# Performance work log

Measured on AMD Instinct MI355X. Metric: run time of the kernel, lower is better.

Reference implementation:

```python
import numpy as np
import jax, jax.numpy as jnp
from jax import lax

D_MODEL = 1024
BATCH = 8
SEQ = 2048
DEPTH = 2

N_MIXERS = 4
MIX_W = D_MODEL // N_MIXERS
HEAD_DIM = 64
N_Q_HEADS = MIX_W // HEAD_DIM
N_KV_HEADS = 2
Q_PER_KV = N_Q_HEADS // N_KV_HEADS
KV_W = N_KV_HEADS * HEAD_DIM
GMLP_GROUPS = 4
GMLP_CHUNK = 128
CMP_LEN = 32
CMP_STRIDE = 16
CMP_HIDDEN = 128
SEL_BLOCK = 64
SEL_TOPK = 8
N_LOCAL_BLOCKS = 2
WINDOW = 512
Q_BLOCK = 128
CONF_KERNEL = 31
SCONV_KERNEL = 3
D_FF = 4 * D_MODEL
NSA_GATE_W = N_Q_HEADS * 3
IN_WIDTHS = (MIX_W, MIX_W, MIX_W, KV_W, KV_W, KV_W, KV_W, KV_W, KV_W, NSA_GATE_W, MIX_W, MIX_W, MIX_W, MIX_W, MIX_W)
IN_COLS = sum(IN_WIDTHS)
NEG_INF = -1e30


def _rms(x, g, eps=1e-6):
    xf = x.astype(jnp.float32)
    y = xf * lax.rsqrt(jnp.mean(xf * xf, axis=-1, keepdims=True) + eps)
    return (y * g.astype(jnp.float32)).astype(x.dtype)


def _layernorm(x, g, b, eps=1e-5):
    xf = x.astype(jnp.float32)
    mu = jnp.mean(xf, axis=-1, keepdims=True)
    var = jnp.mean(jnp.square(xf - mu), axis=-1, keepdims=True)
    return ((xf - mu) * lax.rsqrt(var + eps) * g.astype(jnp.float32) + b.astype(jnp.float32)).astype(x.dtype)


def _causal_depthwise_conv(x, w):
    k = w.shape[0]
    return lax.conv_general_dilated(x, w[:, None, :].astype(x.dtype), window_strides=(1,),
                                    padding=[(k - 1, 0)], dimension_numbers=('NWC', 'WIO', 'NWC'),
                                    feature_group_count=x.shape[-1])


def _gmlp_spatial_gate(u, v, ln_g, ln_b, ws, bs):
    B, S, _ = v.shape
    nc = S // GMLP_CHUNK
    v = _layernorm(v, ln_g, ln_b).reshape(B, nc, GMLP_CHUNK, GMLP_GROUPS, MIX_W // GMLP_GROUPS)
    mask = np.tril(np.ones((GMLP_CHUNK, GMLP_CHUNK), dtype=bool))
    wsm = jnp.where(mask, ws, 0).astype(v.dtype)
    mixed = jnp.einsum('gts,bnsgc->bntgc', wsm, v) + bs.T[None, None, :, :, None].astype(v.dtype)
    return u * mixed.reshape(B, S, MIX_W)


def _overlap_matrix(n_cmp, n_sel):
    cs = np.arange(n_cmp) * CMP_STRIDE
    ce = cs + CMP_LEN
    ss = np.arange(n_sel) * SEL_BLOCK
    se = ss + SEL_BLOCK
    return ((cs[:, None] < se[None, :]) & (ce[:, None] > ss[None, :])).astype(np.float32)


def _nsa(q, kc, vc, ks, vs, kw, vw, gate_logits, q_g, k_g, cmp_pe, cmp_w1, cmp_w2):
    B, S, _ = q.shape
    T = Q_BLOCK
    nqb = S // T
    pos = jnp.arange(S)
    scale = HEAD_DIM ** -0.5
    heads = lambda t: t.reshape(B, S, N_KV_HEADS, HEAD_DIM)
    q = _rms(q.reshape(B, S, N_KV_HEADS, Q_PER_KV, HEAD_DIM), q_g)

    n_cmp = (S - CMP_LEN) // CMP_STRIDE + 1
    cmp_idx = np.arange(n_cmp)[:, None] * CMP_STRIDE + np.arange(CMP_LEN)[None, :]

    def compress(t, pe, w1, w2):
        blk = jnp.take(heads(t), cmp_idx, axis=1) + pe[None, None, :, None, :]
        blk = jnp.swapaxes(blk, 2, 3).reshape(B, n_cmp, N_KV_HEADS, CMP_LEN * HEAD_DIM)
        hid = jax.nn.gelu(jnp.einsum('bnhf,fe->bnhe', blk, w1))
        return jnp.einsum('bnhe,ed->bnhd', hid, w2)

    k_cmp = _rms(compress(kc, cmp_pe[0], cmp_w1[0], cmp_w2[0]), k_g[0])
    v_cmp = compress(vc, cmp_pe[1], cmp_w1[1], cmp_w2[1])
    cmp_valid = cmp_idx[:, -1][None, :] <= np.arange(S)[:, None]
    s = jnp.einsum('bshgd,bnhd->bhgsn', q, k_cmp).astype(jnp.float32) * scale
    p_cmp = jnp.where(cmp_valid, jax.nn.softmax(jnp.where(cmp_valid, s, NEG_INF), axis=-1), 0.0)
    o_cmp = jnp.einsum('bhgsn,bnhd->bshgd', p_cmp.astype(v_cmp.dtype), v_cmp)

    n_sel = S // SEL_BLOCK
    k_top = min(SEL_TOPK, n_sel)
    p_slc = jnp.einsum('bhgsn,nj->bhsj', p_cmp, jnp.asarray(_overlap_matrix(n_cmp, n_sel)))
    blk = np.arange(n_sel)[None, :]
    cur = (np.arange(S) // SEL_BLOCK)[:, None]
    forced = (blk == 0) | ((cur - blk >= 0) & (cur - blk < N_LOCAL_BLOCKS))
    causal = blk <= cur
    score = jnp.where(forced, jnp.inf, jnp.where(causal, p_slc, -jnp.inf))
    sel_idx = lax.top_k(score, k_top)[1]

    ks_h = jnp.swapaxes(_rms(heads(ks), k_g[1]), 1, 2)
    vs_h = jnp.swapaxes(heads(vs), 1, 2)
    gather = jax.vmap(jax.vmap(lambda a, i: a[i]))
    tok_off = jnp.arange(SEL_BLOCK)

    def sel_block(args):
        qb, ib, pb = args
        tok = (ib[..., None] * SEL_BLOCK + tok_off).reshape(B, N_KV_HEADS, T, k_top * SEL_BLOCK)
        flat = tok.reshape(B, N_KV_HEADS, -1)
        kg = gather(ks_h, flat).reshape(B, N_KV_HEADS, T, k_top * SEL_BLOCK, HEAD_DIM)
        vg = gather(vs_h, flat).reshape(B, N_KV_HEADS, T, k_top * SEL_BLOCK, HEAD_DIM)
        sb = jnp.einsum('bthgd,bhtkd->bhgtk', qb, kg).astype(jnp.float32) * scale
        m = (tok <= pb[:, None])[:, :, None]
        pr = jax.nn.softmax(jnp.where(m, sb, NEG_INF), axis=-1).astype(vg.dtype)
        return jnp.einsum('bhgtk,bhtkd->bthgd', pr, vg)

    q_blocks = jnp.moveaxis(q.reshape(B, nqb, T, N_KV_HEADS, Q_PER_KV, HEAD_DIM), 1, 0)
    i_blocks = jnp.moveaxis(sel_idx.reshape(B, N_KV_HEADS, nqb, T, k_top), 2, 0)
    p_blocks = pos.reshape(nqb, T)
    o_sel = jnp.moveaxis(lax.map(sel_block, (q_blocks, i_blocks, p_blocks)), 0, 1)
    o_sel = o_sel.reshape(B, S, N_KV_HEADS, Q_PER_KV, HEAD_DIM)

    kw_h = _rms(heads(kw), k_g[2])
    vw_h = heads(vw)
    win_idx = np.arange(nqb)[:, None] * T + np.arange(WINDOW + T)[None, :]
    kpos = (win_idx - WINDOW)[:, None, :]
    qpos = np.arange(S).reshape(nqb, T)[:, :, None]
    wmask = (kpos <= qpos) & (kpos > qpos - WINDOW) & (kpos >= 0)
    pad = ((0, 0), (WINDOW, 0), (0, 0), (0, 0))
    kb = jnp.take(jnp.pad(kw_h, pad), win_idx, axis=1)
    vb = jnp.take(jnp.pad(vw_h, pad), win_idx, axis=1)
    qb = q.reshape(B, nqb, T, N_KV_HEADS, Q_PER_KV, HEAD_DIM)
    sw = jnp.einsum('bnthgd,bnmhd->bnhgtm', qb, kb).astype(jnp.float32) * scale
    pw = jax.nn.softmax(jnp.where(wmask[:, None, None], sw, NEG_INF), axis=-1).astype(vb.dtype)
    o_win = jnp.einsum('bnhgtm,bnmhd->bnthgd', pw, vb).reshape(B, S, N_KV_HEADS, Q_PER_KV, HEAD_DIM)

    g = jax.nn.sigmoid(gate_logits.reshape(B, S, N_KV_HEADS, Q_PER_KV, 3))
    o = g[..., 0:1] * o_cmp + g[..., 1:2] * o_sel + g[..., 2:3] * o_win
    return o.reshape(B, S, MIX_W)


def setup_inputs(seed: int = 0) -> dict:
    key = jax.random.key(seed)
    ks = jax.random.split(key, 26)
    L = DEPTH
    nrm = lambda k, shape, sc: jax.random.normal(k, shape, jnp.float32) * sc
    res_sc = (2.0 * DEPTH) ** -0.5
    return {
        "x": nrm(ks[0], (BATCH, SEQ, D_MODEL), 1.0),
        "norm1_g": 1.0 + nrm(ks[1], (L, D_MODEL), 0.02),
        "w_in": nrm(ks[2], (L, D_MODEL, IN_COLS), D_MODEL ** -0.5),
        "gmlp_ln_g": 1.0 + nrm(ks[3], (L, MIX_W), 0.02),
        "gmlp_ln_b": nrm(ks[4], (L, MIX_W), 0.02),
        "gmlp_ws": nrm(ks[5], (L, GMLP_GROUPS, GMLP_CHUNK, GMLP_CHUNK), GMLP_CHUNK ** -0.5),
        "gmlp_bs": 1.0 + nrm(ks[6], (L, GMLP_GROUPS, GMLP_CHUNK), 0.02),
        "nsa_q_norm_g": 1.0 + nrm(ks[7], (L, HEAD_DIM), 0.02),
        "nsa_k_norm_g": 1.0 + nrm(ks[8], (L, 3, HEAD_DIM), 0.02),
        "nsa_cmp_pe": nrm(ks[9], (L, 2, CMP_LEN, HEAD_DIM), 0.02),
        "nsa_cmp_w1": nrm(ks[10], (L, 2, CMP_LEN * HEAD_DIM, CMP_HIDDEN), (CMP_LEN * HEAD_DIM) ** -0.5),
        "nsa_cmp_w2": nrm(ks[11], (L, 2, CMP_HIDDEN, HEAD_DIM), CMP_HIDDEN ** -0.5),
        "conf_conv_w": nrm(ks[12], (L, CONF_KERNEL, MIX_W), CONF_KERNEL ** -0.5),
        "conf_conv_b": nrm(ks[13], (L, MIX_W), 0.02),
        "conf_ln_g": 1.0 + nrm(ks[14], (L, MIX_W), 0.02),
        "conf_ln_b": nrm(ks[15], (L, MIX_W), 0.02),
        "sconv_w": nrm(ks[16], (L, SCONV_KERNEL, MIX_W), SCONV_KERNEL ** -0.5),
        "w_branch": nrm(ks[17], (L, N_MIXERS, MIX_W, D_MODEL), MIX_W ** -0.5),
        "w_gate": nrm(ks[18], (L, D_MODEL, N_MIXERS * D_MODEL), D_MODEL ** -0.5),
        "b_gate": nrm(ks[19], (L, N_MIXERS * D_MODEL), 0.02),
        "w_out": nrm(ks[20], (L, D_MODEL, D_MODEL), D_MODEL ** -0.5 * res_sc),
        "norm2_g": 1.0 + nrm(ks[21], (L, D_MODEL), 0.02),
        "w_mlp1": nrm(ks[22], (L, D_MODEL, D_FF), D_MODEL ** -0.5),
        "w_mlp2": nrm(ks[23], (L, D_FF, D_MODEL), D_FF ** -0.5 * res_sc),
    }


def reference(x, norm1_g, w_in, gmlp_ln_g, gmlp_ln_b, gmlp_ws, gmlp_bs, nsa_q_norm_g, nsa_k_norm_g,
              nsa_cmp_pe, nsa_cmp_w1, nsa_cmp_w2, conf_conv_w, conf_conv_b, conf_ln_g, conf_ln_b,
              sconv_w, w_branch, w_gate, b_gate, w_out, norm2_g, w_mlp1, w_mlp2):
    B, S, D = x.shape
    split_points = np.cumsum(IN_WIDTHS)[:-1].tolist()
    for l in range(DEPTH):
        xn = _rms(x, norm1_g[l])
        (gu, gv, q, kc, vc, ks_, vs_, kw, vw, ng, ca, cb, sB, sC, sh) = jnp.split(
            jnp.einsum('bsd,de->bse', xn, w_in[l]), split_points, axis=-1)
        y_a = _gmlp_spatial_gate(jax.nn.gelu(gu), jax.nn.gelu(gv), gmlp_ln_g[l], gmlp_ln_b[l], gmlp_ws[l], gmlp_bs[l])
        y_b = _nsa(q, kc, vc, ks_, vs_, kw, vw, ng, nsa_q_norm_g[l], nsa_k_norm_g[l],
                   nsa_cmp_pe[l], nsa_cmp_w1[l], nsa_cmp_w2[l])
        z = ca * jax.nn.sigmoid(cb)
        z = _causal_depthwise_conv(z, conf_conv_w[l]) + conf_conv_b[l]
        y_c = jax.nn.silu(_layernorm(z, conf_ln_g[l], conf_ln_b[l]))
        y_d = sB * _causal_depthwise_conv(sC * sh, sconv_w[l])
        ys = jnp.stack([y_a, y_b, y_c, y_d], axis=2)
        proj = jnp.einsum('bsnc,ncd->bsnd', ys, w_branch[l])
        gates = jax.nn.sigmoid(jnp.einsum('bsd,de->bse', xn, w_gate[l]) + b_gate[l]).reshape(B, S, N_MIXERS, D)
        mixed = jnp.sum(gates * proj, axis=2)
        x = x + jnp.einsum('bsd,de->bse', mixed, w_out[l])
        hn = _rms(x, norm2_g[l])
        hid = jnp.square(jax.nn.relu(jnp.einsum('bsd,df->bsf', hn, w_mlp1[l])))
        x = x + jnp.einsum('bsf,fd->bsd', hid, w_mlp2[l])
    return x
```

## Files before the change

kernel.hip:

```cpp
#include <hip/hip_runtime.h>
#include <hip/hip_cooperative_groups.h>
#include <cstdio>
namespace cg = cooperative_groups;

#ifndef MULTI_LAUNCH
#define MULTI_LAUNCH 0
#endif

#define DEVI __device__ __forceinline__
typedef unsigned short bfu;
using bf16x8 = __attribute__((ext_vector_type(8))) short;
using bf16x4 = __attribute__((ext_vector_type(4))) short;
using f32x4  = __attribute__((ext_vector_type(4))) float;

constexpr int NTOK = 16384, SEQ = 2048;
constexpr int LDP = 3072;
constexpr int C_GU = 0, C_GV = 256, C_Q = 512, C_KC = 768, C_VC = 896, C_KS = 1024, C_VS = 1152, C_KW = 1280,
              C_VW = 1408, C_CA = 1536, C_CB = 1792, C_SB = 2048, C_SC = 2304, C_SH = 2560, C_NG = 2816;
constexpr int LDS_HALF = 73728;
constexpr int LDS_BYTES = 2 * LDS_HALF;
constexpr int LDX = 1088;
constexpr int LDH = 4160;
constexpr int LDBR = 320;
constexpr int LS = 72;
// ... 169 lines not shown
    ra3_##S = *(const uint4*)(Ac + 3 * strA + (size_t)(KT) * 128 + voffA);      \
    rb0_##S = *(const uint4*)(Bc + (size_t)(KT) * 128 + voffB);                 \
    rb1_##S = *(const uint4*)(Bc + strB + (size_t)(KT) * 128 + voffB);          \
  } while (0)
#define L_STORE(S, AW, BW)                                                  \
  do {                                                                      \
    *(uint4*)((AW) + ((tid) >> 3) * LS8 + wsw) = ra0_##S;          \
    *(uint4*)((AW) + ((tid + 512) >> 3) * LS8 + wsw) = ra1_##S;    \
    *(uint4*)((AW) + ((tid + 1024) >> 3) * LS8 + wsw) = ra2_##S;   \
    *(uint4*)((AW) + ((tid + 1536) >> 3) * LS8 + wsw) = ra3_##S;   \
    *(uint4*)((BW) + ((tid) >> 3) * LS8 + wsw) = rb0_##S;          \
    *(uint4*)((BW) + ((tid + 512) >> 3) * LS8 + wsw) = rb1_##S;    \
  } while (0)
#define COMPUTE(BUF)                                                                                              \
  do {                                                                                                            \
    const bfu* Ab = As + (BUF) * 256 * LS8;                                                                       \
    const bfu* Bb = Bs + (BUF) * 128 * LS8;                                                                       \
    _Pragma("unroll") for (int ks = 0; ks < 2; ++ks) {                                                            \
      bf16x8 tf[4];                                                                                               \
      _Pragma("unroll") for (int mi = 0; mi < 4; ++mi)                                                            \
        tf[mi] = *(const bf16x8*)(Ab + (wm * 64 + mi * 16 + fr) * LS8 + (((ks * 4 + fq) ^ rsw) * 8));                         \
      if constexpr (PF2) {                                                                                        \
        bf16x8 wf[4];                                                                                             \
        _Pragma("unroll") for (int ni = 0; ni < 4; ++ni)                                                          \
          wf[ni] = *(const bf16x8*)(Bb + (wn * 64 + ni * 16 + fr) * LS8 + (((ks * 4 + fq) ^ rsw) * 8));                       \
        _Pragma("unroll") for (int ni = 0; ni < 4; ++ni)                                                          \
          _Pragma("unroll") for (int mi = 0; mi < 4; ++mi)                                                        \
            acc[ni][mi] = __builtin_amdgcn_mfma_f32_16x16x32_bf16(wf[ni], tf[mi], acc[ni][mi], 0, 0, 0);          \
      } else {                                                                                                    \
        _Pragma("unroll") for (int ni = 0; ni < 4; ++ni) {                                                        \
          bf16x8 wf1 = *(const bf16x8*)(Bb + (wn * 64 + ni * 16 + fr) * LS8 + (((ks * 4 + fq) ^ rsw) * 8));                   \
          _Pragma("unroll") for (int mi = 0; mi < 4; ++mi)                                                        \
            acc[ni][mi] = __builtin_amdgcn_mfma_f32_16x16x32_bf16(wf1, tf[mi], acc[ni][mi], 0, 0, 0);             \
          __builtin_amdgcn_sched_barrier(0);                                                                      \
        }                                                                                                         \
      }                                                                                                           \
    }                                                                                                             \
  } while (0)
  if constexpr (PF2) {
    G_LOAD(0, 0);
    if (nkt > 1) G_LOAD(1, 1);
    L_STORE(0, As, Bs);
    __syncthreads();
#pragma unroll 1
    for (int kt = 0; kt < nkt; kt += 2) {
      if (kt + 2 < nkt) G_LOAD(0, kt + 2);
      COMPUTE(0);
      if (kt + 1 < nkt) L_STORE(1, As + 256 * LS8, Bs + 128 * LS8);
      __syncthreads();
      if (kt + 1 < nkt) {
        if (kt + 3 < nkt) G_LOAD(1, kt + 3);
        COMPUTE(1);
        if (kt + 2 < nkt) L_STORE(0, As, Bs);
        __syncthreads();
      }
    }
  } else {
    G_LOAD(0, 0);
    L_STORE(0, As, Bs);
    __syncthreads();
#pragma unroll 1
    for (int kt = 0; kt < nkt; ++kt) {
      const int buf = kt & 1;
      const bool more = kt + 1 < nkt;
      if (more) G_LOAD(0, kt + 1);
      COMPUTE(buf);
      if (more) L_STORE(0, As + (buf ^ 1) * 256 * LS8, Bs + (buf ^ 1) * 128 * LS8);
      __syncthreads();
    }
  }
#undef G_LOAD
#undef L_STORE
#undef COMPUTE
}

#define RAW_BARRIER() do { asm volatile("s_waitcnt lgkmcnt(0)" ::: "memory"); __builtin_amdgcn_s_barrier(); } while (0)
DEVI void glds16(const char* g, char* l) {
  __builtin_amdgcn_global_load_lds((const unsigned*)g, (__attribute__((address_space(3))) unsigned*)l, 16, 0, 0);
}
struct GUnit { const bfu* A; const bfu* B; int lda, ldb, nkt; };
struct GRing { int st, st2; };

template <bool WIDE>
DEVI void gemm8s(f32x4 (&acc)[4][4], const GUnit& cur, const GUnit& nxt, bool has_next, bool first, GRing& rg, bfu* lds) {
  constexpr int STGB = 384 * 128;
  const int tid = get_tid512(), lane = tid & 63, wid = tid >> 6, wm = wid >> 1, wn = wid & 1;
  const int fr = lane & 15, fq = lane >> 4;
  const int rsw = fr >> 1;
  const int lc = (tid & 7) ^ ((tid >> 4) & 7);
  const int rr = tid >> 3;
  const int lc8 = lc * 8;
  char* lbase = (char*)lds + __builtin_amdgcn_readfirstlane(wid) * 1024;
  const int nkt = cur.nkt;
#define ISSUE(AC, BC, SA, SB, VA, VB, KT, ST)                                      \
  do {                                                                             \
    char* sb = lbase + (ST) * STGB;                                                \
    const size_t ko = (size_t)(KT) * 128;                                          \
    glds16((AC) + ko + (VA), sb);                                                  \
    glds16((AC) + (SA) + ko + (VA), sb + 8192);                                    \
    glds16((AC) + 2 * (SA) + ko + (VA), sb + 16384);                               \
    glds16((AC) + 3 * (SA) + ko + (VA), sb + 24576);                               \
    glds16((BC) + ko + (VB), sb + 32768);                                          \
    glds16((BC) + (SB) + ko + (VB), sb + 40960);                                   \
  } while (0)
  const char* Acc = (const char*)cur.A;
  const char* Bcc = (const char*)cur.B;
  const size_t sAc = (size_t)64 * cur.lda * 2, sBc = (size_t)64 * cur.ldb * 2;
  const char* Acn = (const char*)nxt.A;
  const char* Bcn = (const char*)nxt.B;
  const size_t sAn = (size_t)64 * nxt.lda * 2, sBn = (size_t)64 * nxt.ldb * 2;
  if (first) {
    asm volatile("s_waitcnt vmcnt(0)" ::: "memory");
    const unsigned v0A = (unsigned)((rr * cur.lda + lc8) * 2), v0B = (unsigned)((rr * cur.ldb + lc8) * 2);
    ISSUE(Acc, Bcc, sAc, sBc, v0A, v0B, 0, rg.st);
    ISSUE(Acc, Bcc, sAc, sBc, v0A, v0B, 1, (rg.st == 2) ? 0 : rg.st + 1);
  }
  int st = rg.st, st2 = rg.st2;
  const int grp = WIDE ? 0 : __builtin_amdgcn_readfirstlane(wid >> 2);
  if (grp == 0) {
#pragma unroll 1
  for (int kt = 0; kt < nkt; ++kt) {
    if (kt == 0 && !first) asm volatile("s_waitcnt vmcnt(0)" ::: "memory");
    else asm volatile("s_waitcnt vmcnt(6)" ::: "memory");
    RAW_BARRIER();
    const bool own = (kt + 2 < nkt);
    const bool fromn = !own && has_next;
    const int tk = own ? kt + 2 : (fromn ? kt + 2 - nkt : nkt - 1);
    const char* Ai = fromn ? Acn : Acc;
    const char* Bi = fromn ? Bcn : Bcc;
    const size_t sAi = fromn ? sAn : sAc, sBi = fromn ? sBn : sBc;
    const int ldai_ = fromn ? nxt.lda : cur.lda, ldbi_ = fromn ? nxt.ldb : cur.ldb;
    const unsigned vAi = (unsigned)((rr * ldai_ + lc8) * 2), vBi = (unsigned)((rr * ldbi_ + lc8) * 2);
    const bfu* Ab = (const bfu*)((const char*)lds + st * STGB);
    const bfu* Bb = Ab + 256 * 64;
    bf16x8 tf[2][4], wf[2][4];
#pragma unroll
    for (int ks = 0; ks < 2; ++ks) {
#pragma unroll
      for (int mi = 0; mi < 4; ++mi) tf[ks][mi] = *(const bf16x8*)(Ab + (wm * 64 + mi * 16 + fr) * 64 + (((ks * 4 + fq) ^ rsw) * 8));
#pragma unroll
      for (int ni = 0; ni < 4; ++ni) wf[ks][ni] = *(const bf16x8*)(Bb + (wn * 64 + ni * 16 + fr) * 64 + (((ks * 4 + fq) ^ rsw) * 8));
    }
    ISSUE(Ai, Bi, sAi, sBi, vAi, vBi, tk, st2);
#pragma unroll
    for (int ks = 0; ks < 2; ++ks)
#pragma unroll
      for (int ni = 0; ni < 4; ++ni)
#pragma unroll
        for (int mi = 0; mi < 4; ++mi)
          acc[ni][mi] = __builtin_amdgcn_mfma_f32_16x16x32_bf16(wf[ks][ni], tf[ks][mi], acc[ni][mi], 0, 0, 0);
    if constexpr (WIDE) {
      __builtin_amdgcn_sched_group_barrier(0x100, 8, 0);
#pragma unroll
      for (int i = 0; i < 6; ++i) {
        __builtin_amdgcn_sched_group_barrier(0x008, 2, 0);
        __builtin_amdgcn_sched_group_barrier(0x020, 1, 0);
      }
#pragma unroll
      for (int i = 0; i < 4; ++i) {
        __builtin_amdgcn_sched_group_barrier(0x008, 1, 0);
        __builtin_amdgcn_sched_group_barrier(0x100, 2, 0);
      }
      __builtin_amdgcn_sched_group_barrier(0x008, 16, 0);
    }
    st = (st == 2) ? 0 : st + 1;
    st2 = (st2 == 2) ? 0 : st2 + 1;
  }
  } else {
    bf16x8 ctf[4], cwf[4];
#pragma unroll
    for (int i = 0; i < 4; ++i) { ctf[i] = bf16x8{0, 0, 0, 0, 0, 0, 0, 0}; cwf[i] = bf16x8{0, 0, 0, 0, 0, 0, 0, 0}; }
#pragma unroll 1
  for (int kt = 0; kt < nkt; ++kt) {
    if (kt == 0 && !first) asm volatile("s_waitcnt vmcnt(0)" ::: "memory");
    else asm volatile("s_waitcnt vmcnt(6)" ::: "memory");
    RAW_BARRIER();
    const bool own = (kt + 2 < nkt);
    const bool fromn = !own && has_next;
    const int tk = own ? kt + 2 : (fromn ? kt + 2 - nkt : nkt - 1);
    const char* Ai = fromn ? Acn : Acc;
    const char* Bi = fromn ? Bcn : Bcc;
    const size_t sAi = fromn ? sAn : sAc, sBi = fromn ? sBn : sBc;
    const int ldai_ = fromn ? nxt.lda : cur.lda, ldbi_ = fromn ? nxt.ldb : cur.ldb;
    const unsigned vAi = (unsigned)((rr * ldai_ + lc8) * 2), vBi = (unsigned)((rr * ldbi_ + lc8) * 2);
    const bfu* Ab = (const bfu*)((const char*)lds + st * STGB);
    const bfu* Bb = Ab + 256 * 64;
    ISSUE(Ai, Bi, sAi, sBi, vAi, vBi, tk, st2);
#pragma unroll
    for (int ni = 0; ni < 4; ++ni)
#pragma unroll
      for (int mi = 0; mi < 4; ++mi)
        acc[ni][mi] = __builtin_amdgcn_mfma_f32_16x16x32_bf16(cwf[ni], ctf[mi], acc[ni][mi], 0, 0, 0);
    __builtin_amdgcn_sched_barrier(0);
    bf16x8 tf0[4], wf0[4];
#pragma unroll
    for (int mi = 0; mi < 4; ++mi) tf0[mi] = *(const bf16x8*)(Ab + (wm * 64 + mi * 16 + fr) * 64 + ((fq ^ rsw) * 8));
#pragma unroll
    for (int ni = 0; ni < 4; ++ni) wf0[ni] = *(const bf16x8*)(Bb + (wn * 64 + ni * 16 + fr) * 64 + ((fq ^ rsw) * 8));
#pragma unroll
    for (int ni = 0; ni < 4; ++ni)
#pragma unroll
      for (int mi = 0; mi < 4; ++mi)
        acc[ni][mi] = __builtin_amdgcn_mfma_f32_16x16x32_bf16(wf0[ni], tf0[mi], acc[ni][mi], 0, 0, 0);
    bf16x8 tf1[4], wf1[4];
#pragma unroll
    for (int mi = 0; mi < 4; ++mi) tf1[mi] = *(const bf16x8*)(Ab + (wm * 64 + mi * 16 + fr) * 64 + (((4 + fq) ^ rsw) * 8));
#pragma unroll
    for (int ni = 0; ni < 4; ++ni) wf1[ni] = *(const bf16x8*)(Bb + (wn * 64 + ni * 16 + fr) * 64 + (((4 + fq) ^ rsw) * 8));
#pragma unroll
    for (int i = 0; i < 4; ++i) { ctf[i] = tf1[i]; cwf[i] = wf1[i]; }
    st = (st == 2) ? 0 : st + 1;
    st2 = (st2 == 2) ? 0 : st2 + 1;
  }
#pragma unroll
    for (int ni = 0; ni < 4; ++ni)
#pragma unroll
      for (int mi = 0; mi < 4; ++mi)
        acc[ni][mi] = __builtin_amdgcn_mfma_f32_16x16x32_bf16(cwf[ni], ctf[mi], acc[ni][mi], 0, 0, 0);
  }
  rg.st = st; rg.st2 = st2;
  if (!has_next) {
    asm volatile("s_waitcnt vmcnt(0)" ::: "memory");
    RAW_BARRIER();
  }
#undef ISSUE
}

DEVI void gemm16s(f32x4 (&acc)[4][8], const GUnit& cur, const GUnit& nxt, bool has_next, bool first, int& stg, bfu* lds) {
  constexpr int STGB = 512 * 128;
  const int tid = get_tid512(), lane = tid & 63, wid = tid >> 6, wm = wid >> 2, wn = wid & 3;
  const int fr = lane & 15, fq = lane >> 4;
  const int rsw = fr >> 1;
  const int lc = (tid & 7) ^ ((tid >> 4) & 7);
  const int rr = tid >> 3;
  const int lc8 = lc * 8;
  char* lbase = (char*)lds + __builtin_amdgcn_readfirstlane(wid) * 1024;
  const int nkt = cur.nkt;
#define ISSUE16(AC, BC, SA, SB, VA, VB, KT, ST)                                    \
  do {                                                                             \
    char* sb = lbase + (ST) * STGB;                                                \
    const size_t ko = (size_t)(KT) * 128;                                          \
    glds16((AC) + ko + (VA), sb);                                                  \
    glds16((AC) + (SA) + ko + (VA), sb + 8192);                                    \
    glds16((AC) + 2 * (SA) + ko + (VA), sb + 16384);                               \
    glds16((AC) + 3 * (SA) + ko + (VA), sb + 24576);                               \
    glds16((BC) + ko + (VB), sb + 32768);                                          \
    glds16((BC) + (SB) + ko + (VB), sb + 40960);                                   \
    glds16((BC) + 2 * (SB) + ko + (VB), sb + 49152);                               \
    glds16((BC) + 3 * (SB) + ko + (VB), sb + 57344);                               \
  } while (0)
  const char* Acc = (const char*)cur.A;
  const char* Bcc = (const char*)cur.B;
  const size_t sAc = (size_t)64 * cur.lda * 2, sBc = (size_t)64 * cur.ldb * 2;
  const char* Acn = (const char*)nxt.A;
  const char* Bcn = (const char*)nxt.B;
  const size_t sAn = (size_t)64 * nxt.lda * 2, sBn = (size_t)64 * nxt.ldb * 2;
  int st = stg;
  if (first) {
    asm volatile("s_waitcnt vmcnt(0)" ::: "memory");
    ISSUE16(Acc, Bcc, sAc, sBc, (unsigned)((rr * cur.lda + lc8) * 2), (unsigned)((rr * cur.ldb + lc8) * 2), 0, st);
  }
#define G16_HEAD()                                                                                         \
    asm volatile("s_waitcnt vmcnt(0)" ::: "memory");     \
    RAW_BARRIER();                                        \
    const bool own = (kt + 1 < nkt);                                                                          \
    const bool fromn = !own && has_next;                                                                      \
    const int tk = own ? kt + 1 : (fromn ? 0 : nkt - 1);        \
    const char* Ai = fromn ? Acn : Acc;                                                                       \
    const char* Bi = fromn ? Bcn : Bcc;                                                                       \
    const size_t sAi = fromn ? sAn : sAc, sBi = fromn ? sBn : sBc;                                            \
    const int ldai_ = fromn ? nxt.lda : cur.lda, ldbi_ = fromn ? nxt.ldb : cur.ldb;                           \
    const unsigned vAi = (unsigned)((rr * ldai_ + lc8) * 2), vBi = (unsigned)((rr * ldbi_ + lc8) * 2);         \
    const bfu* Ab = (const bfu*)((const char*)lds + st * STGB);                                               \
    const bfu* Bb = Ab + 256 * 64;
#define G16_RD(TF, WF, KS)                                                                                                  \
    _Pragma("unroll") for (int mi = 0; mi < 8; ++mi)                                                                         \
      TF[mi] = *(const bf16x8*)(Ab + (wm * 128 + mi * 16 + fr) * 64 + ((((KS) * 4 + fq) ^ rsw) * 8));                        \
    _Pragma("unroll") for (int ni = 0; ni < 4; ++ni)                                                                         \
      WF[ni] = *(const bf16x8*)(Bb + (wn * 64 + ni * 16 + fr) * 64 + ((((KS) * 4 + fq) ^ rsw) * 8));
#define G16_MM(TF, WF)                                                                                        \
    _Pragma("unroll") for (int ni = 0; ni < 4; ++ni)                                                           \
      _Pragma("unroll") for (int mi = 0; mi < 8; ++mi)                                                         \
        acc[ni][mi] = __builtin_amdgcn_mfma_f32_16x16x32_bf16(WF[ni], TF[mi], acc[ni][mi], 0, 0, 0);
  const int grp = __builtin_amdgcn_readfirstlane(wid >> 2);
  if (grp == 0) {
#pragma unroll 1
    for (int kt = 0; kt < nkt; ++kt) {
      G16_HEAD()
      bf16x8 tf0[8], wf0[4];
      G16_RD(tf0, wf0, 0)
      ISSUE16(Ai, Bi, sAi, sBi, vAi, vBi, tk, st ^ 1);
      G16_MM(tf0, wf0)
      bf16x8 tf1[8], wf1[4];
      G16_RD(tf1, wf1, 1)
      G16_MM(tf1, wf1)
      __builtin_amdgcn_sched_group_barrier(0x100, 12, 0);
#pragma unroll
      for (int i = 0; i < 8; ++i) {
        __builtin_amdgcn_sched_group_barrier(0x008, 3, 0);
        __builtin_amdgcn_sched_group_barrier(0x020, 1, 0);
      }
#pragma unroll
      for (int i = 0; i < 12; ++i) {
        __builtin_amdgcn_sched_group_barrier(0x008, 1, 0);
        __builtin_amdgcn_sched_group_barrier(0x100, 1, 0);
      }
      __builtin_amdgcn_sched_group_barrier(0x008, 28, 0);
      st ^= 1;
    }
  } else {
    bf16x8 ctf[8], cwf[4];
#pragma unroll
    for (int mi = 0; mi < 8; ++mi) ctf[mi] = bf16x8{0, 0, 0, 0, 0, 0, 0, 0};
#pragma unroll
    for (int ni = 0; ni < 4; ++ni) cwf[ni] = bf16x8{0, 0, 0, 0, 0, 0, 0, 0};
#pragma unroll 1
    for (int kt = 0; kt < nkt; ++kt) {
      G16_HEAD()
      ISSUE16(Ai, Bi, sAi, sBi, vAi, vBi, tk, st ^ 1);
      G16_MM(ctf, cwf)
      bf16x8 tf0[8], wf0[4];
      G16_RD(tf0, wf0, 0)
      G16_MM(tf0, wf0)
      bf16x8 tf1[8], wf1[4];
      G16_RD(tf1, wf1, 1)
#pragma unroll
      for (int mi = 0; mi < 8; ++mi) ctf[mi] = tf1[mi];
#pragma unroll
      for (int ni = 0; ni < 4; ++ni) cwf[ni] = wf1[ni];
#pragma unroll
      for (int i = 0; i < 8; ++i) {
        __builtin_amdgcn_sched_group_barrier(0x008, 4, 0);
        __builtin_amdgcn_sched_group_barrier(0x020, 1, 0);
      }
      __builtin_amdgcn_sched_group_barrier(0x100, 12, 0);
#pragma unroll
      for (int i = 0; i < 12; ++i) {
        __builtin_amdgcn_sched_group_barrier(0x008, 2, 0);
        __builtin_amdgcn_sched_group_barrier(0x100, 1, 0);
      }
      __builtin_amdgcn_sched_group_barrier(0x008, 8, 0);
      st ^= 1;
    }
    G16_MM(ctf, cwf)
  }
#undef G16_HEAD
#undef G16_RD
#undef G16_MM
  stg = st;
  if (!has_next) {
    asm volatile("s_waitcnt vmcnt(0)" ::: "memory");
    RAW_BARRIER();
  }
#undef ISSUE16
}

DEVI void zero_acc8(f32x4 (&acc)[4][8]) {
#pragma unroll
  for (int a = 0; a < 4; ++a)
#pragma unroll
    for (int b = 0; b < 8; ++b) acc[a][b] = f32x4{0.f, 0.f, 0.f, 0.f};
}

DEVI bool tile_map(int it, int NT, int& mt, int& nt) {
  const int x = blockIdx.x & 7, j = blockIdx.x >> 3, nxb = gridDim.x >> 3;
  const int q = it * nxb + j;
  if (q >= 8 * NT) return false;
  const int band = q / (4 * NT), r = q - band * 4 * NT;
  nt = r >> 2;
  mt = x * 8 + band * 4 + (r & 3);
  return true;
}

template <int NI>
DEVI void zero_acc(f32x4 (&acc)[NI][4]) {
#pragma unroll
  for (int a = 0; a < NI; ++a)
#pragma unroll
    for (int b = 0; b < 4; ++b) acc[a][b] = f32x4{0.f, 0.f, 0.f, 0.f};
}

DEVI void cvt_tile(const float* __restrict__ src, int ld_src, int col0, int valid, bfu* __restrict__ dst, int ld_dst,
                   char* lds_raw, const float* __restrict__ gain = nullptr) {
  float* tile = (float*)lds_raw;
  const int tid = get_tid();
  __syncthreads();
#pragma unroll
  for (int i = 0; i < 4; ++i) {
    int id = tid + 256 * i;
    int row = id >> 4, c4 = id & 15;
    float4 v = make_float4(0.f, 0.f, 0.f, 0.f);
    if (c4 * 4 < valid) v = *(const float4*)(src + (long)row * ld_src + col0 + c4 * 4);
    if (gain) { const float gk = gain[row]; v.x *= gk; v.y *= gk; v.z *= gk; v.w *= gk; }
    float* t = tile + row * 65 + c4 * 4;
    t[0] = v.x; t[1] = v.y; t[2] = v.z; t[3] = v.w;
  }
  __syncthreads();
#pragma unroll
  for (int i = 0; i < 2; ++i) {
    int id = tid + 256 * i;
    int n = id >> 3, kc = id & 7;
    uint4 o;
    o.x = pack2(tile[(kc * 8 + 0) * 65 + n], tile[(kc * 8 + 1) * 65 + n]);
    o.y = pack2(tile[(kc * 8 + 2) * 65 + n], tile[(kc * 8 + 3) * 65 + n]);
    o.z = pack2(tile[(kc * 8 + 4) * 65 + n], tile[(kc * 8 + 5) * 65 + n]);
    o.w = pack2(tile[(kc * 8 + 6) * 65 + n], tile[(kc * 8 + 7) * 65 + n]);
    *(uint4*)(dst + (long)n * ld_dst + kc * 8) = o;
  }
}

constexpr int P1_CVT = 4484;
constexpr int P1_BIAS = 2;
constexpr int P1_RMS = 1024;
constexpr int P1_ITEMS = P1_CVT + P1_BIAS + P1_RMS;

DEVI void rms_rows(const float* __restrict__ x, float* __restrict__ ssq, bfu* __restrict__ dst, int item) {
  const int lane = get_tid() & 63, wid = get_tid() >> 6;
  float4 v[4][4];
#pragma unroll
  for (int r = 0; r < 4; ++r) {
    const float4* xr = (const float4*)(x + ((long)item * 16 + wid * 4 + r) * 1024);
#pragma unroll
    for (int i = 0; i < 4; ++i) v[r][i] = xr[lane + 64 * i];
  }
#pragma unroll
  for (int r = 0; r < 4; ++r) {
    long row = (long)item * 16 + wid * 4 + r;
    float ss = 0.f;
#pragma unroll
    for (int i = 0; i < 4; ++i) ss += v[r][i].x * v[r][i].x + v[r][i].y * v[r][i].y + v[r][i].z * v[r][i].z + v[r][i].w * v[r][i].w;
    ss = wave_sum(ss);
    if (lane == 0) *(float4*)(ssq + row * 4) = make_float4(ss, 0.f, 0.f, 0.f);
#pragma unroll
    for (int i = 0; i < 4; ++i) {
      uint2 o;
      o.x = pack2(v[r][i].x, v[r][i].y);
      o.y = pack2(v[r][i].z, v[r][i].w);
      *(uint2*)(dst + row * LDX + (lane + 64 * i) * 4) = o;
    }
  }
}
DEVI float row_ssq(const float* __restrict__ ssq, long m) {
  const float4 q = *(const float4*)(ssq + m * 4);
  float v = (q.x + q.y) + (q.z + q.w);
  asm volatile("" : "+v"(v));
  return v;
}
DEVI float ssq_rstd(float v) { return rsqrtf(v * (1.f / 1024.f) + 1e-6f); }
DEVI float* stage_rstd(const float* __restrict__ ssq, int m0, int it, char* lds) {
  float* rsS = (float*)(lds + 131072 + 8192) + (it & 1) * 256;
  const int t = get_tid512();
  if (t < 256) {
    const float4 q = *(const float4*)(ssq + (long)(m0 + t) * 4);
    rsS[t] = ssq_rstd((q.x + q.y) + (q.z + q.w));
  }
  return rsS;
}

DEVI void phase1(const Params& p, int l, char* lds) {
  char* ws = p.ws;
  const float* xin = (l == 0) ? p.in[0] : p.out;
  const int n_items = P1_CVT + P1_BIAS + (l == 0 ? P1_RMS : 0);
  for (int item = vblk(); item < n_items; item += vgrid()) {
    int i = item;
    if (i < P1_CVT) {
      if (i < 768) {
        int kt = i / 48, nt = i % 48;
        int col0, valid;
        if (nt < 24) { col0 = nt * 64; valid = 64; }
        else if (nt < 44) { col0 = nt * 64 + 12; valid = 64; }
        else if (nt == 44) { col0 = 1536; valid = 12; }
        else { col0 = 0; valid = 0; }
        cvt_tile(p.in[2] + (long)l * 1024 * 2828 + (long)kt * 64 * 2828, 2828, col0, valid,
                 (bfu*)(ws + OFF_WIN) + (long)nt * 64 * LDX + kt * 64, LDX, lds, p.in[1] + l * 1024 + kt * 64);
        continue;
// ... 675 lines not shown
      mx = fmaxf(mx, __shfl_xor(mx, 32));
      float ps = 0.f;
#pragma unroll
      for (int tt = 0; tt < 2; ++tt)
#pragma unroll
        for (int ksub = 0; ksub < 4; ++ksub)
#pragma unroll
          for (int j = 0; j < 4; ++j) {
            float sv = s[tt][g][ksub][j];
            float pv = (sv > -5e29f) ? __builtin_amdgcn_exp2f(sv - mx) : 0.f;
            s[tt][g][ksub][j] = pv;
            ps += pv;
          }
      ps += __shfl_xor(ps, 16);
      ps += __shfl_xor(ps, 32);
      inv[g] = ps > 0.f ? 1.f / ps : 0.f;
    }
#pragma unroll
    for (int tt = 0; tt < 2; ++tt)
#pragma unroll
      for (int ksub = 0; ksub < 4; ++ksub) {
#pragma unroll
        for (int g = 0; g < 2; ++g) s[tt][g][ksub] *= inv[g];
        float G = 0.f;
#pragma unroll
        for (int g = 0; g < 2; ++g) G += s[tt][g][ksub][0] + s[tt][g][ksub][1] + s[tt][g][ksub][2] + s[tt][g][ksub][3];
        float Lv = s[tt][0][ksub][3] + s[tt][1][ksub][3];
        int J = tt * 16 + ksub * 4 + fq;
        Gs[tokl * 33 + J] = G;
        Ls_[tokl * 33 + J] = Lv;
      }
    f32x4 o[2][4];
#pragma unroll
    for (int g = 0; g < 2; ++g)
#pragma unroll
      for (int d = 0; d < 4; ++d) o[g][d] = f32x4{0.f, 0.f, 0.f, 0.f};
    pv_accum(o, s[0], Vb, fr, fq);
    if (ntile == 2) pv_accum(o, s[1], Vb + 64 * LS, fr, fq);
#pragma unroll
    for (int g = 0; g < 2; ++g)
#pragma unroll
      for (int d = 0; d < 4; ++d) fin[g][d] += o[g][d] * gate[g][0];
  }
  __syncthreads();
  if (tid < 64) {
    const int cur = qt;
    unsigned forced = 1u | (1u << cur) | (cur > 0 ? (1u << (cur - 1)) : 0u);
    unsigned sel = forced;
    int cnt = __popc(forced);
    for (int J = 0; J < 32; ++J) {
      float v = Gs[tid * 33 + J];
      if (J > 0) v += Ls_[tid * 33 + J - 1];
      Pb[tid * 33 + J] = v;
    }
    while (cnt < 8) {
      int best = -1;
      float bv = -1.f;
      for (int J = 0; J <= cur; ++J) {
        float v = Pb[tid * 33 + J];
        if (!((sel >> J) & 1u) && v > bv) { bv = v; best = J; }
      }
      if (best < 0) break;
      sel |= 1u << best;
      ++cnt;
    }
    selm[tid] = sel;
    unsigned om = sel;
#pragma unroll
    for (int o = 32; o >= 1; o >>= 1) om |= (unsigned)__shfl_xor((int)om, o);
    if (tid == 0) selm[64] = om;
  }
  __syncthreads();
  const unsigned mysel = selm[tokl];
  const unsigned ormask = selm[64];

  uint4 rk0, rk1, rv0, rv1;
#define KV_LOAD(KB, VB, JJ)                                                           \
  do {                                                                               \
    rk0 = *(const uint4*)((KB) + (long)((JJ) * 64 + (tid >> 3)) * LDP + (tid & 7) * 8);        \
    rk1 = *(const uint4*)((KB) + (long)((JJ) * 64 + 32 + (tid >> 3)) * LDP + (tid & 7) * 8);   \
    rv0 = *(const uint4*)((VB) + (long)(tid >> 3) * SEQ + (JJ) * 64 + (tid & 7) * 8);          \
    rv1 = *(const uint4*)((VB) + (long)(32 + (tid >> 3)) * SEQ + (JJ) * 64 + (tid & 7) * 8);   \
  } while (0)
#define KV_STORE()                                                    \
  do {                                                                \
    *(uint4*)(Kb + (tid >> 3) * LS + (tid & 7) * 8) = rk0;            \
    *(uint4*)(Kb + (32 + (tid >> 3)) * LS + (tid & 7) * 8) = rk1;     \
    *(uint4*)(Vb + (tid >> 3) * LS + (tid & 7) * 8) = rv0;            \
    *(uint4*)(Vb + (32 + (tid >> 3)) * LS + (tid & 7) * 8) = rv1;     \
  } while (0)
  {
    AttnState st;
    attn_init(st);
    const bfu* kbase = proj + tokbase * LDP + C_KS + h * 64;
    const bfu* vbase = (const bfu*)(p.ws + OFF_VST) + ((long)b * 128 + h * 64) * SEQ;
    unsigned rem = ormask & ((2u << qt) - 1u);
    if (tid == 0) nsa_cnt[vhalf()] = __popc(rem);
    __syncthreads();
    const int niter = max(nsa_cnt[0], nsa_cnt[1]);
    int j = __ffs(rem) - 1;
    KV_LOAD(kbase, vbase, j);
    for (int itx = 0; itx < niter; ++itx) {
      const bool active = (rem != 0u);
      if (active) { j = __ffs(rem) - 1; rem &= rem - 1; }
      __syncthreads();
      if (active) KV_STORE();
      __syncthreads();
      if (active) {
        if (rem) {
          int jn = __ffs(rem) - 1;
          KV_LOAD(kbase, vbase, jn);
        }
        const bool insel = (mysel >> j) & 1u;
        const int hi = insel ? ((j == qt) ? tokl : 63) : -1;
        if (__builtin_amdgcn_ballot_w64(insel) != 0ull) attn_step(st, qf, Kb, Vb, hi, -1, fr, fq);
      }
    }
#pragma unroll
    for (int g = 0; g < 2; ++g) {
      const float lsum = attn_rowsum(st, g);
      float sc = (lsum > 0.f ? 1.f / lsum : 0.f) * gate[g][1];
#pragma unroll
      for (int d = 0; d < 4; ++d) fin[g][d] += st.o[g][d] * sc;
    }
  }
  {
    AttnState st;
    attn_init(st);
    const bfu* kbase = proj + tokbase * LDP + C_KW + h * 64;
    const bfu* vbase = (const bfu*)(p.ws + OFF_VWT) + ((long)b * 128 + h * 64) * SEQ;
    int j = qt - 8 < 0 ? 0 : qt - 8;
    KV_LOAD(kbase, vbase, j);
    for (; j <= qt; ++j) {
      __syncthreads();
      KV_STORE();
      __syncthreads();
      if (j < qt) {
        int jn = j + 1;
        KV_LOAD(kbase, vbase, jn);
      }
      attn_step(st, qf, Kb, Vb, (j == qt) ? tokl : 63, (j == qt - 8) ? tokl : -1, fr, fq);
    }
#pragma unroll
    for (int g = 0; g < 2; ++g) {
      const float lsum = attn_rowsum(st, g);
      float sc = (lsum > 0.f ? 1.f / lsum : 0.f) * gate[g][2];
#pragma unroll
      for (int d = 0; d < 4; ++d) fin[g][d] += st.o[g][d] * sc;
    }
  }
  bfu* y = (bfu*)(p.ws + OFF_Y) + (tokbase + mytok) * LDX + 256 + h * 128;
#pragma unroll
  for (int g = 0; g < 2; ++g)
#pragma unroll
    for (int d = 0; d < 4; ++d) store_bf4(y + g * 64 + d * 16 + fq * 4, fin[g][d]);
}

constexpr int P3B_EXTRA = P3_GMLP + P3_CONF + P3_SCONV;
DEVI void pull_extras(const Params& p, int l, char* lds, volatile int* nsa_cnt, int max_pulls) {
  unsigned* q = (unsigned*)(p.ws + OFF_BAR) + 3500 + l;
  for (int n = 0; n < max_pulls; ++n) {
    __syncthreads();
    if (threadIdx.x == 0) nsa_cnt[2] = (int)atomicAdd(q, 2u);
    __syncthreads();
    const int base = nsa_cnt[2];
    if (base >= P3B_EXTRA) break;
    int i = base + vhalf();
    if (i < P3_GMLP) { gmlp_item(p, l, i, lds); continue; }
    i -= P3_GMLP;
    if (i < P3_CONF) { conf_item(p, l, i, lds); continue; }
    i -= P3_CONF;
    sconv_item(p, l, i);
  }
}
DEVI void phase3b(const Params& p, int l, char* lds, volatile int* nsa_cnt) {
  for (int item = vblk(); item < 512; item += vgrid()) nsa_item(p, l, item, lds, nsa_cnt);
  pull_extras(p, l, lds, nsa_cnt, 1 << 30);
}

DEVI void phase4(const Params& p, int l, char* lds, float* p4s) {
  const bfu* xn = (const bfu*)(p.ws + OFF_XN);
  const bfu* y = (const bfu*)(p.ws + OFF_Y);
  const bfu* wg = (const bfu*)(p.ws + OFF_WGATE);
  const bfu* wb = (const bfu*)(p.ws + OFF_WBR);
  bfu* mixed = (bfu*)(p.ws + OFF_MIX);
  const float* bg = p.in[19] + (long)l * 4096;
  const int lane = get_tid512() & 63, wid = get_tid512() >> 6, wm = wid >> 1, wn = wid & 1, fr = lane & 15, fq = lane >> 4;
  GRing rg{0, 2};
  int mt, nt;
  bool have = tile_map(0, 8, mt, nt);
  for (int it = 0; have; ++it) {
    int mt2 = 0, nt2 = 0;
    const bool have2 = tile_map(it + 1, 8, mt2, nt2);
    const int m0 = mt * 256, n0 = nt * 128;
    uint2 mixp[4][4];
    {
      const int t = get_tid512();
      p4s[t] = bg[(t >> 7) * 1024 + n0 + (t & 127)];
      if (t < 256) {
        const float4 q = *(const float4*)((const float*)(p.ws + OFF_SSQA) + (long)(m0 + t) * 4);
        p4s[512 + t] = ssq_rstd((q.x + q.y) + (q.z + q.w));
      }
    }
#pragma unroll 1
    for (int bb = 0; bb < 4; ++bb) {
      f32x4 acc[4][4];
      uint2 gp[4][4];
      const GUnit ug{xn + (long)m0 * LDX, wg + ((long)bb * 1024 + n0) * LDX, LDX, LDX, 16};
      const GUnit up{y + (long)m0 * LDX + bb * 256, wb + ((long)bb * 1024 + n0) * LDBR, LDX, LDBR, 4};
      const int m0n = (bb < 3) ? m0 : mt2 * 256, n0n = (bb < 3) ? n0 : nt2 * 128, bbn = (bb < 3) ? bb + 1 : 0;
      const GUnit un{xn + (long)m0n * LDX, wg + ((long)bbn * 1024 + n0n) * LDX, LDX, LDX, 16};
      zero_acc<4>(acc);
      gemm8s<false>(acc, ug, up, true, it == 0 && bb == 0, rg, (bfu*)lds);
#pragma unroll
      for (int ni = 0; ni < 4; ++ni) {
        const float4 bv = *(const float4*)(p4s + bb * 128 + wn * 64 + ni * 16 + fq * 4);
#pragma unroll
        for (int mi = 0; mi < 4; ++mi) {
          const float rsm = p4s[512 + wm * 64 + mi * 16 + fr];
          gp[ni][mi].x = pack2(sigmoidf_(acc[ni][mi][0] * rsm + bv.x), sigmoidf_(acc[ni][mi][1] * rsm + bv.y));
          gp[ni][mi].y = pack2(sigmoidf_(acc[ni][mi][2] * rsm + bv.z), sigmoidf_(acc[ni][mi][3] * rsm + bv.w));
        }
      }
      zero_acc<4>(acc);
      gemm8s<false>(acc, up, un, (bb < 3) || have2, false, rg, (bfu*)lds);
#pragma unroll
      for (int ni = 0; ni < 4; ++ni)
#pragma unroll
        for (int mi = 0; mi < 4; ++mi) {
          float v0 = lo2f(gp[ni][mi].x) * acc[ni][mi][0];
          float v1 = hi2f(gp[ni][mi].x) * acc[ni][mi][1];
          float v2 = lo2f(gp[ni][mi].y) * acc[ni][mi][2];
          float v3 = hi2f(gp[ni][mi].y) * acc[ni][mi][3];
          if (bb > 0) {
            v0 += lo2f(mixp[ni][mi].x); v1 += hi2f(mixp[ni][mi].x);
            v2 += lo2f(mixp[ni][mi].y); v3 += hi2f(mixp[ni][mi].y);
          }
          mixp[ni][mi].x = pack2(v0, v1);
          mixp[ni][mi].y = pack2(v2, v3);
        }
    }
#pragma unroll
    for (int ni = 0; ni < 4; ++ni)
#pragma unroll
      for (int mi = 0; mi < 4; ++mi) {
        int n = n0 + wn * 64 + ni * 16 + fq * 4;
        int m = m0 + wm * 64 + mi * 16 + fr;
        *(uint2*)(mixed + (long)m * LDX + n) = mixp[ni][mi];
      }
    mt = mt2; nt = nt2; have = have2;
  }
}

DEVI void phase_resid_gemm(const Params& p, const bfu* A, int lda, int nkt, const bfu* wT, int ldb, const float* resid32,
                           float* ssq_out, float* out32, char* lds) {
  const int lane = get_tid512() & 63, wid = get_tid512() >> 6, wm = wid >> 2, wn = wid & 3, fr = lane & 15, fq = lane >> 4;
  bfu* xs = (bfu*)(p.ws + OFF_XN);
  float* part = (float*)(lds + 131072);
  int stg = 0;
  int mt, nt;
  bool have = tile_map(0, 4, mt, nt);
  for (int it = 0; have; ++it) {
    int mt2 = 0, nt2 = 0;
    const bool have2 = tile_map(it + 1, 4, mt2, nt2);
    const int m0 = mt * 256, n0 = nt * 256;
    const GUnit cur{A + (long)m0 * lda, wT + (long)n0 * ldb, lda, ldb, nkt};
    const GUnit nxt{A + (long)mt2 * 256 * lda, wT + (long)nt2 * 256 * ldb, lda, ldb, nkt};
    f32x4 acc[4][8];
    zero_acc8(acc);
    gemm16s(acc, cur, nxt, have2, it == 0, stg, (bfu*)lds);
    const int nt_cur = nt;
    mt = mt2; nt = nt2; have = have2;
#pragma unroll
    for (int mi = 0; mi < 8; ++mi) {
      const int m = m0 + wm * 128 + mi * 16 + fr;
      float ss = 0.f;
#pragma unroll
      for (int ni = 0; ni < 4; ++ni) {
        const int n = n0 + wn * 64 + ni * 16 + fq * 4;
        float4 r;
        if (resid32) r = *(const float4*)(resid32 + (long)m * 1024 + n);
        else { const uint2 u = *(const uint2*)(xs + (long)m * LDX + n); r = make_float4(lo2f(u.x), hi2f(u.x), lo2f(u.y), hi2f(u.y)); }
        float4 o;
        o.x = r.x + acc[ni][mi][0]; o.y = r.y + acc[ni][mi][1]; o.z = r.z + acc[ni][mi][2]; o.w = r.w + acc[ni][mi][3];
        if (out32) *(float4*)(out32 + (long)m * 1024 + n) = o;
        else {
          uint2 ob; ob.x = pack2(o.x, o.y); ob.y = pack2(o.z, o.w);
          *(uint2*)(xs + (long)m * LDX + n) = ob;
          const float q0 = lo2f(ob.x), q1 = hi2f(ob.x), q2 = lo2f(ob.y), q3 = hi2f(ob.y);
          ss += q0 * q0 + q1 * q1 + q2 * q2 + q3 * q3;
        }
      }
      if (!out32) {
        ss += __shfl_xor(ss, 16);
        ss += __shfl_xor(ss, 32);
        if (fq == 0) part[(wm * 128 + mi * 16 + fr) * 4 + wn] = ss;
      }
    }
    if (!out32) {
      RAW_BARRIER();
      if (get_tid512() < 256) {
        const float4 q = *(const float4*)(part + get_tid512() * 4);
        ssq_out[(long)(m0 + get_tid512()) * 4 + nt_cur] = (q.x + q.y) + (q.z + q.w);
      }
      RAW_BARRIER();
    }
  }
}
// ... 177 lines not shown
```

Measured before the change: 1.610 ms.

## Double-buffer NSA KV tiles, relax GEMM waits, retune schedule and nontemporal loads

The NSA selected and sliding-window attention loops now alternate between two LDS KV buffers. This removes one __syncthreads per iteration, since the store to the next buffer no longer has to wait for readers of the current one. The gate/branch GEMM calls pass a new 'clean' flag that skips the full vmcnt(0) drain at the start of chained GEMM units, so prefetches can stay in flight. Smaller edits retune the sched_group_barrier counts in the 16-wide GEMM and switch a tile transpose load to nontemporal. The double buffer relies on LDS having room for a second KV tile, and the dropped waits and barriers raise the risk of races if any ordering assumption is wrong.

```diff
diff --git a/kernel.hip b/kernel.hip
--- a/kernel.hip
+++ b/kernel.hip
@@ -275,7 +275,8 @@
 struct GRing { int st, st2; };
 
 template <bool WIDE>
-DEVI void gemm8s(f32x4 (&acc)[4][4], const GUnit& cur, const GUnit& nxt, bool has_next, bool first, GRing& rg, bfu* lds) {
+DEVI void gemm8s(f32x4 (&acc)[4][4], const GUnit& cur, const GUnit& nxt, bool has_next, bool first, GRing& rg, bfu* lds,
+                   bool clean = false) {
   constexpr int STGB = 384 * 128;
   const int tid = get_tid512(), lane = tid & 63, wid = tid >> 6, wm = wid >> 1, wn = wid & 1;
   const int fr = lane & 15, fq = lane >> 4;
@@ -313,7 +314,7 @@
   if (grp == 0) {
 #pragma unroll 1
   for (int kt = 0; kt < nkt; ++kt) {
-    if (kt == 0 && !first) asm volatile("s_waitcnt vmcnt(0)" ::: "memory");
+    if (kt == 0 && !first && !clean) asm volatile("s_waitcnt vmcnt(0)" ::: "memory");
     else asm volatile("s_waitcnt vmcnt(6)" ::: "memory");
     RAW_BARRIER();
     const bool own = (kt + 2 < nkt);
@@ -365,7 +366,7 @@
     for (int i = 0; i < 4; ++i) { ctf[i] = bf16x8{0, 0, 0, 0, 0, 0, 0, 0}; cwf[i] = bf16x8{0, 0, 0, 0, 0, 0, 0, 0}; }
 #pragma unroll 1
   for (int kt = 0; kt < nkt; ++kt) {
-    if (kt == 0 && !first) asm volatile("s_waitcnt vmcnt(0)" ::: "memory");
+    if (kt == 0 && !first && !clean) asm volatile("s_waitcnt vmcnt(0)" ::: "memory");
     else asm volatile("s_waitcnt vmcnt(6)" ::: "memory");
     RAW_BARRIER();
     const bool own = (kt + 2 < nkt);
@@ -490,7 +491,7 @@
       __builtin_amdgcn_sched_group_barrier(0x100, 12, 0);
 #pragma unroll
       for (int i = 0; i < 8; ++i) {
-        __builtin_amdgcn_sched_group_barrier(0x008, 3, 0);
+        __builtin_amdgcn_sched_group_barrier(0x008, 2, 0);
         __builtin_amdgcn_sched_group_barrier(0x020, 1, 0);
       }
 #pragma unroll
@@ -498,7 +499,7 @@
         __builtin_amdgcn_sched_group_barrier(0x008, 1, 0);
         __builtin_amdgcn_sched_group_barrier(0x100, 1, 0);
       }
-      __builtin_amdgcn_sched_group_barrier(0x008, 28, 0);
+      __builtin_amdgcn_sched_group_barrier(0x008, 36, 0);
       st ^= 1;
     }
   } else {
@@ -583,7 +584,10 @@
     int id = tid + 256 * i;
     int row = id >> 4, c4 = id & 15;
     float4 v = make_float4(0.f, 0.f, 0.f, 0.f);
-    if (c4 * 4 < valid) v = *(const float4*)(src + (long)row * ld_src + col0 + c4 * 4);
+    if (c4 * 4 < valid) {
+      const f32x4 w = __builtin_nontemporal_load((const f32x4*)(src + (long)row * ld_src + col0 + c4 * 4));
+      v = make_float4(w[0], w[1], w[2], w[3]);
+    }
     if (gain) { const float gk = gain[row]; v.x *= gk; v.y *= gk; v.z *= gk; v.w *= gk; }
     float* t = tile + row * 65 + c4 * 4;
     t[0] = v.x; t[1] = v.y; t[2] = v.z; t[3] = v.w;
@@ -1425,13 +1429,14 @@
     rv0 = *(const uint4*)((VB) + (long)(tid >> 3) * SEQ + (JJ) * 64 + (tid & 7) * 8);          \
     rv1 = *(const uint4*)((VB) + (long)(32 + (tid >> 3)) * SEQ + (JJ) * 64 + (tid & 7) * 8);   \
   } while (0)
-#define KV_STORE()                                                    \
-  do {                                                                \
-    *(uint4*)(Kb + (tid >> 3) * LS + (tid & 7) * 8) = rk0;            \
-    *(uint4*)(Kb + (32 + (tid >> 3)) * LS + (tid & 7) * 8) = rk1;     \
-    *(uint4*)(Vb + (tid >> 3) * LS + (tid & 7) * 8) = rv0;            \
-    *(uint4*)(Vb + (32 + (tid >> 3)) * LS + (tid & 7) * 8) = rv1;     \
+#define KV_STORE(KO)                                                       \
+  do {                                                                     \
+    *(uint4*)(Kb + (KO) + (tid >> 3) * LS + (tid & 7) * 8) = rk0;          \
+    *(uint4*)(Kb + (KO) + (32 + (tid >> 3)) * LS + (tid & 7) * 8) = rk1;   \
+    *(uint4*)(Vb + (KO) + (tid >> 3) * LS + (tid & 7) * 8) = rv0;          \
+    *(uint4*)(Vb + (KO) + (32 + (tid >> 3)) * LS + (tid & 7) * 8) = rv1;   \
   } while (0)
+  int kvo = 0;
   {
     AttnState st;
     attn_init(st);
@@ -1446,8 +1451,7 @@
     for (int itx = 0; itx < niter; ++itx) {
       const bool active = (rem != 0u);
       if (active) { j = __ffs(rem) - 1; rem &= rem - 1; }
-      __syncthreads();
-      if (active) KV_STORE();
+      if (active) KV_STORE(kvo);
       __syncthreads();
       if (active) {
         if (rem) {
@@ -1456,7 +1460,8 @@
         }
         const bool insel = (mysel >> j) & 1u;
         const int hi = insel ? ((j == qt) ? tokl : 63) : -1;
-        if (__builtin_amdgcn_ballot_w64(insel) != 0ull) attn_step(st, qf, Kb, Vb, hi, -1, fr, fq);
+        if (__builtin_amdgcn_ballot_w64(insel) != 0ull) attn_step(st, qf, Kb + kvo, Vb + kvo, hi, -1, fr, fq);
+        kvo ^= 64 * LS;
       }
     }
 #pragma unroll
@@ -1475,14 +1480,14 @@
     int j = qt - 8 < 0 ? 0 : qt - 8;
     KV_LOAD(kbase, vbase, j);
     for (; j <= qt; ++j) {
-      __syncthreads();
-      KV_STORE();
+      KV_STORE(kvo);
       __syncthreads();
       if (j < qt) {
         int jn = j + 1;
         KV_LOAD(kbase, vbase, jn);
       }
-      attn_step(st, qf, Kb, Vb, (j == qt) ? tokl : 63, (j == qt - 8) ? tokl : -1, fr, fq);
+      attn_step(st, qf, Kb + kvo, Vb + kvo, (j == qt) ? tokl : 63, (j == qt - 8) ? tokl : -1, fr, fq);
+      kvo ^= 64 * LS;
     }
 #pragma unroll
     for (int g = 0; g < 2; ++g) {
@@ -1554,7 +1559,7 @@
       const int m0n = (bb < 3) ? m0 : mt2 * 256, n0n = (bb < 3) ? n0 : nt2 * 128, bbn = (bb < 3) ? bb + 1 : 0;
       const GUnit un{xn + (long)m0n * LDX, wg + ((long)bbn * 1024 + n0n) * LDX, LDX, LDX, 16};
       zero_acc<4>(acc);
-      gemm8s<false>(acc, ug, up, true, it == 0 && bb == 0, rg, (bfu*)lds);
+      gemm8s<false>(acc, ug, up, true, it == 0 && bb == 0, rg, (bfu*)lds, bb > 0);
 #pragma unroll
       for (int ni = 0; ni < 4; ++ni) {
         const float4 bv = *(const float4*)(p4s + bb * 128 + wn * 64 + ni * 16 + fq * 4);
@@ -1566,7 +1571,7 @@
         }
       }
       zero_acc<4>(acc);
-      gemm8s<false>(acc, up, un, (bb < 3) || have2, false, rg, (bfu*)lds);
+      gemm8s<false>(acc, up, un, (bb < 3) || have2, false, rg, (bfu*)lds, true);
 #pragma unroll
       for (int ni = 0; ni < 4; ++ni)
 #pragma unroll
```

Measured after the change: 1.601 ms (median of 2 runs). About the same (-0.5%).
